# Performance work log

Hardware: AMD Instinct MI355X
Metric: run time of the kernel (lower is better)

## Reference

```python
"""Hybrid bidirectional encoder layer: parallel windowed-GQA-with-sink branch and dilated sliding-window attention branch merged by per-channel sigmoid gates, then a squared-ReLU MLP, with a final RMSNorm.

Inputs:  x_prompt (BATCH, SEQ, D_MODEL), x_sample (DEC_BATCH, DEC_SEQ, D_MODEL), plus weights.
Outputs: (y_prompt (BATCH, SEQ, D_MODEL), y_sample (DEC_BATCH, DEC_SEQ, D_MODEL)).
A shared T5 relative-position bias table (REL_BUCKETS, A_HEADS + B_HEADS) is added to the logits of both attention branches.
"""
import jax, jax.numpy as jnp
from jax import lax
import numpy as np

D_MODEL = 1024
BATCH = 8
SEQ = 2048
DEPTH = 1
DEC_BATCH = 8
DEC_SEQ = 8192

HEAD_DIM = 64
A_HEADS = 8
A_KV_HEADS = 2
A_WINDOW = 128
B_GROUPS = ((128, 1), (512, 4), (2048, 16))
B_HEADS_PER_GROUP = 4
B_HEADS = B_HEADS_PER_GROUP * len(B_GROUPS)
N_BIAS_HEADS = A_HEADS + B_HEADS
REL_BUCKETS = 32
REL_MAX_DISTANCE = 1024
D_FF = 4 * D_MODEL
A_Q = A_HEADS * HEAD_DIM
A_KV = A_KV_HEADS * HEAD_DIM
B_W = B_HEADS * HEAD_DIM
B_OUT = B_HEADS_PER_GROUP * HEAD_DIM
IN_COLS = A_Q + 2 * A_KV + 3 * B_W + 2 * D_MODEL
RMS_EPS = 1e-6
NEG_INF = -1e30


def _rmsnorm(x, g):
    x32 = x.astype(jnp.float32)
    y = x32 * lax.rsqrt(jnp.mean(x32 * x32, axis=-1, keepdims=True) + RMS_EPS)
    return (y * g.astype(jnp.float32)).astype(x.dtype)


def _rel_bucket(rel):
    half = REL_BUCKETS // 2
    max_exact = half // 2
    n = np.abs(rel)
    large = max_exact + (np.log(np.maximum(n, 1) / max_exact)
                         / np.log(REL_MAX_DISTANCE / max_exact) * (half - max_exact)).astype(np.int32)
    large = np.minimum(large, half - 1)
    return (np.where(rel > 0, half, 0) + np.where(n < max_exact, n, large)).astype(np.int32)


def _banded_attention(q, k, v, n, dist_scale, bias_table, sink):
    b, L, H, dh = q.shape
    G = k.shape[2]
    r = H // G
    nb = -(-L // n)
    Lp = nb * n
    qb = jnp.pad(q, ((0, 0), (0, Lp - L), (0, 0), (0, 0))).reshape(b, nb, n, G, r, dh)
    kv_pad = ((0, 0), (n, Lp - L + n), (0, 0), (0, 0))
    kp = jnp.pad(k, kv_pad).reshape(b, nb + 2, n, G, dh)
    vp = jnp.pad(v, kv_pad).reshape(b, nb + 2, n, G, dh)
    kb = jnp.concatenate([kp[:, :-2], kp[:, 1:-1], kp[:, 2:]], axis=2)
    vb = jnp.concatenate([vp[:, :-2], vp[:, 1:-1], vp[:, 2:]], axis=2)
    s = jnp.einsum('bnqgrd,bnkgd->bngrqk', qb, kb).astype(jnp.float32) * (dh ** -0.5)
    rel = np.arange(3 * n)[None, :] - n - np.arange(n)[:, None]
    bias = bias_table.astype(jnp.float32)[_rel_bucket(rel * dist_scale)]
    bias = jnp.transpose(bias.reshape(n, 3 * n, G, r), (2, 3, 0, 1))
    kpos = np.arange(nb)[:, None] * n + np.arange(3 * n)[None, :] - n
    valid = (np.abs(rel) <= n)[None] & ((kpos >= 0) & (kpos < L))[:, None, :]
    logits = jnp.where(valid[None, :, None, None], s + bias, NEG_INF)
    m = jnp.max(logits, axis=-1)
    if sink is not None:
        sink_r = sink.astype(jnp.float32).reshape(G, r)[..., None]
        m = jnp.maximum(m, sink_r)
    p = jnp.exp(logits - m[..., None])
    denom = jnp.sum(p, axis=-1)
    if sink is not None:
        denom = denom + jnp.exp(sink_r - m)
    o = jnp.einsum('bngrqk,bnkgd->bnqgrd', p.astype(vb.dtype), vb).astype(jnp.float32)
    o = o / jnp.transpose(denom, (0, 1, 4, 2, 3))[..., None]
    o = o.reshape(b, Lp, H, dh)[:, :L].astype(q.dtype)
    lse = jnp.transpose(m + jnp.log(denom), (0, 1, 4, 2, 3)).reshape(b, Lp, H)[:, :L]
    return o, lse


def _to_residues(t, dil):
    b, S = t.shape[:2]
    t = jnp.moveaxis(t.reshape((b, S // dil, dil) + t.shape[2:]), 2, 1)
    return t.reshape((b * dil, S // dil) + t.shape[3:])


def _from_residues(t, dil):
    bd, L = t.shape[:2]
    t = jnp.moveaxis(t.reshape((bd // dil, dil, L) + t.shape[2:]), 1, 2)
    return t.reshape((bd // dil, L * dil) + t.shape[3:])


def _dilated_mixture(q, k, v, bias_b):
    b, S, _, dh = q.shape
    outs, lses = [], []
    for gi, (window, dil) in enumerate(B_GROUPS):
        hs = slice(gi * B_HEADS_PER_GROUP, (gi + 1) * B_HEADS_PER_GROUP)
        o, lse = _banded_attention(_to_residues(q[:, :, hs], dil), _to_residues(k[:, :, hs], dil),
                                   _to_residues(v[:, :, hs], dil), window // (2 * dil), dil,
                                   bias_b[:, hs], None)
        outs.append(_from_residues(o, dil))
        lses.append(_from_residues(lse, dil))
    alpha = jax.nn.softmax(jnp.stack(lses), axis=0)
    o = jnp.sum(alpha[..., None] * jnp.stack(outs).astype(jnp.float32), axis=0)
    return o.astype(q.dtype).reshape(b, S, B_OUT)


def _layer(x, rel_bias, g_mix, w_in, b_gate, w_branch_a, w_branch_b, w_out, sink, g_mlp, w_up, w_down):
    b, S, _ = x.shape
    h = _rmsnorm(x, g_mix)
    z = h @ w_in
    o1 = A_Q
    o2 = o1 + A_KV
    o3 = o2 + A_KV
    o4 = o3 + B_W
    o5 = o4 + B_W
    o6 = o5 + B_W
    qa = z[..., :o1].reshape(b, S, A_HEADS, HEAD_DIM)
    ka = z[..., o1:o2].reshape(b, S, A_KV_HEADS, HEAD_DIM)
    va = z[..., o2:o3].reshape(b, S, A_KV_HEADS, HEAD_DIM)
    qb = z[..., o3:o4].reshape(b, S, B_HEADS, HEAD_DIM)
    kb = z[..., o4:o5].reshape(b, S, B_HEADS, HEAD_DIM)
    vb = z[..., o5:o6].reshape(b, S, B_HEADS, HEAD_DIM)
    gates = jax.nn.sigmoid((z[..., o6:] + b_gate).astype(jnp.float32)).astype(x.dtype)
    gates = gates.reshape(b, S, 2, D_MODEL)
    o_a, _ = _banded_attention(qa, ka, va, A_WINDOW, 1, rel_bias[:, :A_HEADS], sink)
    o_b = _dilated_mixture(qb, kb, vb, rel_bias[:, A_HEADS:])
    merged = gates[:, :, 0] * (o_a.reshape(b, S, A_Q) @ w_branch_a) + gates[:, :, 1] * (o_b @ w_branch_b)
    x = x + merged @ w_out
    h = _rmsnorm(x, g_mlp)
    return x + jnp.square(jax.nn.relu(h @ w_up)) @ w_down


def _encoder(x, rel_bias, g_mix, w_in, b_gate, w_branch_a, w_branch_b, w_out, attn_sink, g_mlp, w_up, w_down, g_final):
    for l in range(DEPTH):
        x = _layer(x, rel_bias, g_mix[l], w_in[l], b_gate[l], w_branch_a[l], w_branch_b[l], w_out[l],
                   attn_sink[l], g_mlp[l], w_up[l], w_down[l])
    return _rmsnorm(x, g_final)


def setup_inputs(seed: int = 0) -> dict:
    key = jax.random.key(seed)
    ks = jax.random.split(key, 14)

    def nrm(k, shape, scale):
        return scale * jax.random.normal(k, shape, jnp.float32)

    return {
        'x_prompt': nrm(ks[0], (BATCH, SEQ, D_MODEL), 1.0),
        'x_sample': nrm(ks[1], (DEC_BATCH, DEC_SEQ, D_MODEL), 1.0),
        'rel_bias': nrm(ks[2], (REL_BUCKETS, N_BIAS_HEADS), 0.5),
        'g_mix': 1.0 + nrm(ks[3], (DEPTH, D_MODEL), 0.05),
        'w_in': nrm(ks[4], (DEPTH, D_MODEL, IN_COLS), D_MODEL ** -0.5),
        'b_gate': nrm(ks[5], (DEPTH, 2 * D_MODEL), 0.1),
        'w_branch_a': nrm(ks[6], (DEPTH, A_Q, D_MODEL), A_Q ** -0.5),
        'w_branch_b': nrm(ks[7], (DEPTH, B_OUT, D_MODEL), B_OUT ** -0.5),
        'w_out': nrm(ks[8], (DEPTH, D_MODEL, D_MODEL), D_MODEL ** -0.5),
        'attn_sink': nrm(ks[9], (DEPTH, A_HEADS), 0.5),
        'g_mlp': 1.0 + nrm(ks[10], (DEPTH, D_MODEL), 0.05),
        'w_up': nrm(ks[11], (DEPTH, D_MODEL, D_FF), D_MODEL ** -0.5),
        'w_down': nrm(ks[12], (DEPTH, D_FF, D_MODEL), D_FF ** -0.5),
        'g_final': 1.0 + nrm(ks[13], (D_MODEL,), 0.05),
    }


def reference(x_prompt, x_sample, rel_bias, g_mix, w_in, b_gate, w_branch_a, w_branch_b, w_out,
              attn_sink, g_mlp, w_up, w_down, g_final):
    y_prompt = _encoder(x_prompt, rel_bias, g_mix, w_in, b_gate, w_branch_a, w_branch_b, w_out,
                        attn_sink, g_mlp, w_up, w_down, g_final)
    y_sample = _encoder(x_sample, rel_bias, g_mix, w_in, b_gate, w_branch_a, w_branch_b, w_out,
                        attn_sink, g_mlp, w_up, w_down, g_final)
    return (y_prompt, y_sample)
```

## Files before the change

### kernel.hip

```cpp
#include <hip/hip_runtime.h>
#include <hip/hip_cooperative_groups.h>
#include <cstdio>
#include <cstdint>
namespace cg = cooperative_groups;
namespace pg8 {
#define PG8_LAS __attribute__((address_space(3)))
typedef unsigned short bf16_t;
typedef short bf16x8 __attribute__((ext_vector_type(8)));
typedef float f32x4 __attribute__((ext_vector_type(4)));
typedef unsigned u32x4 __attribute__((ext_vector_type(4)));
constexpr int BM = 256, BK = 64, HALF = 128, HTB = HALF * BK * 2  , STAGE_BYTES = 8 * HTB, NXCD = 8, WGM = 8;

__host__ __device__ __forceinline__ int lds_byte(int r, int c) { const int st = (r >> 4) * 2 + (c >> 5), rr = r & 15, cc = c & 31, ob = rr * 64 + cc * 2; return st * 1024 + (ob ^ (((ob >> 9) & 1) << 5)); }
__host__ __device__ __forceinline__ void stage_rc(int b, int& R, int& C) { const int st = b / 1024, sb = b % 1024, swz = sb ^ (((sb >> 9) & 1) << 5); R = (st >> 1) * 16 + swz / 64; C = (st & 1) * 32 + (swz % 64) / 2; }
__host__ __device__ __forceinline__ int perm32(int rho) { const int n = rho >> 4, i = rho & 15; return 8 * (i >> 2) + 4 * n + (i & 3); }

struct Unit { int pm, pn; };
struct Gemm { const bf16_t* A; const bf16_t* Bt; int M, N, K; int scale_b = 0x7F7F7F7F; };

struct StaticOrder {
    int nM, nN, nwg, G, c;
    __host__ __device__ void init(int M, int N, int G_, int c_) { nM = M / BM; nN = N / BM; nwg = nM * nN; G = G_; c = c_; }
    __host__ __device__ bool next(int i, Unit& u) const {
        const long L = (long)i * G + c; if (L >= nwg) return false;
// ... 215 lines not shown
            for (int bj = 0; bj < 2; ++bj)
#pragma unroll
                for (int n = 0; n < 2; ++n) bv[bj][n] = *(const f32x4*)(bgate + col0 + bj * HALF + 4 * n);
#pragma unroll
            for (int ai = 0; ai < 2; ++ai)
#pragma unroll
                for (int m = 0; m < 4; ++m) { unsigned char* rowp = (unsigned char*)Gt + (size_t)(row0 + ai * HALF + m * 16) * GC + col0;
#pragma unroll
                    for (int bj = 0; bj < 2; ++bj) { f32x4 v0 = acc[ai][bj][m][0] * 0.03125f + bv[bj][0], v1 = acc[ai][bj][m][1] * 0.03125f + bv[bj][1];
                        unsigned q[8];
#pragma unroll
                        for (int e = 0; e < 4; ++e) { q[e] = (unsigned)__builtin_rintf(255.f * __builtin_amdgcn_rcpf(1.f + __builtin_amdgcn_exp2f(-LOG2E * v0[e]))); q[4 + e] = (unsigned)__builtin_rintf(255.f * __builtin_amdgcn_rcpf(1.f + __builtin_amdgcn_exp2f(-LOG2E * v1[e]))); }
                        u32x2g w; w.x = q[0] | (q[1] << 8) | (q[2] << 16) | (q[3] << 24); w.y = q[4] | (q[5] << 8) | (q[6] << 16) | (q[7] << 24);
                        *(u32x2g*)(rowp + bj * HALF) = w; } }
        } else {
            const int seqL = (u.pm * BM < TP) ? 2048 : 8192, lsh = (u.pm * BM < TP) ? 11 : 13;
#pragma unroll
            for (int bj = 0; bj < 2; ++bj) {
                const int hslot = (u.pn * BM + bj * HALF + wc * 32) >> 6; const int within = (wc & 1) * 32 + 8 * fq;
                int dsh = 0; if (hslot >= 12) { const int gi = ((hslot - 12) % 12) >> 2; dsh = gi == 0 ? 0 : (gi == 1 ? 2 : 4); }
                bf16_t* hb = Z + (size_t)hslot * TT * 64 + within;
#pragma unroll
                for (int ai = 0; ai < 2; ++ai)
#pragma unroll
                    for (int m = 0; m < 4; ++m) { const int r = row0 + ai * HALF + m * 16; const int rr = r - TP * (r >= TP ? 1 : 0); const int seq0 = r - (rr & (seqL - 1)); const int t = rr & (seqL - 1);
                        const int pos = seq0 + ((t & ((1 << dsh) - 1)) << (lsh - dsh)) + (t >> dsh);
                        const f32x4 v0 = acc[ai][bj][m][0] * 0.03125f, v1 = acc[ai][bj][m][1] * 0.03125f;
                        u32x4 w; w.x = cvt_pk_bf16(v0[0], v0[1]); w.y = cvt_pk_bf16(v0[2], v0[3]); w.z = cvt_pk_bf16(v1[0], v1[1]); w.w = cvt_pk_bf16(v1[2], v1[3]);
                        *(u32x4*)(hb + (size_t)pos * 64) = w; } }
        }
    }
};
struct EpiGate2 {
    static constexpr bool PERM = true, AFTER_DRAIN = false; static constexpr int MID_T = 8;
    bf16_t* O; const unsigned char* Gt;
    __device__ __forceinline__ void mid(f32x4 (&acc)[2][2][4][2], const Unit& u, int wr, int wc, int fr, int fq) const {
        asm volatile("" : "+v"(fr), "+v"(fq));
        const int row0 = u.pm * BM + wr * 64 + fr, col0 = u.pn * BM + wc * 32 + 8 * fq;
#pragma unroll
        for (int ai = 0; ai < 2; ++ai)
#pragma unroll
            for (int m = 0; m < 4; ++m) { const size_t r = (size_t)(row0 + ai * HALF + m * 16);
#pragma unroll
                for (int bj = 0; bj < 2; ++bj) {
                    const u32x2g a = *(const u32x2g*)(Gt + r * GC + col0 + bj * HALF), b = *(const u32x2g*)(Gt + r * GC + DM + col0 + bj * HALF);
                    f32x4 v0 = acc[ai][bj][m][0], v1 = acc[ai][bj][m][1];
#define G2R(aw, bw, sh) ((float)(((aw) >> (sh)) & 0xffu) * __builtin_amdgcn_rcpf(fmaxf((float)(((bw) >> (sh)) & 0xffu), 0.5f)))
                    v0[0] *= G2R(a.x, b.x, 0); v0[1] *= G2R(a.x, b.x, 8); v0[2] *= G2R(a.x, b.x, 16); v0[3] *= G2R(a.x, b.x, 24);
                    v1[0] *= G2R(a.y, b.y, 0); v1[1] *= G2R(a.y, b.y, 8); v1[2] *= G2R(a.y, b.y, 16); v1[3] *= G2R(a.y, b.y, 24);
#undef G2R
                    acc[ai][bj][m][0] = v0; acc[ai][bj][m][1] = v1; }
                asm volatile("" ::: "memory"); }
    }
    __device__ __forceinline__ void operator()(const f32x4 (&acc)[2][2][4][2], const Unit& u, int wr, int wc, int fr, int fq) const {
        asm volatile("" : "+v"(fr), "+v"(fq));
        const int row0 = u.pm * BM + wr * 64 + fr, col0 = u.pn * BM + wc * 32 + 8 * fq;
#pragma unroll
        for (int ai = 0; ai < 2; ++ai)
#pragma unroll
            for (int m = 0; m < 4; ++m) { const size_t r = (size_t)(row0 + ai * HALF + m * 16);
#pragma unroll
                for (int bj = 0; bj < 2; ++bj) {
                    const u32x2g b = *(const u32x2g*)(Gt + r * GC + DM + col0 + bj * HALF);
                    f32x4 v0 = acc[ai][bj][m][0], v1 = acc[ai][bj][m][1];
#define G2B(bw, sh) fmaxf((float)(((bw) >> (sh)) & 0xffu), 0.5f)
                    v0[0] *= G2B(b.x, 0); v0[1] *= G2B(b.x, 8); v0[2] *= G2B(b.x, 16); v0[3] *= G2B(b.x, 24);
                    v1[0] *= G2B(b.y, 0); v1[1] *= G2B(b.y, 8); v1[2] *= G2B(b.y, 16); v1[3] *= G2B(b.y, 24);
#undef G2B
                    u32x2g w; w.x = pk4_fp8g(v0[0] * 16.f, v0[1] * 16.f, v0[2] * 16.f, v0[3] * 16.f); w.y = pk4_fp8g(v1[0] * 16.f, v1[1] * 16.f, v1[2] * 16.f, v1[3] * 16.f);
                    *(u32x2g*)((unsigned char*)O + r * DM + col0 + bj * HALF) = w; }
                asm volatile("" ::: "memory"); }
    }
};
template <bool WB> struct EpiRes {
    static constexpr bool PERM = true, AFTER_DRAIN = false; static constexpr int MID_T = 0;
    const float* xp; const float* xs;
    float* out; bf16_t* xb; float* ssq; float ascale;
    __device__ __forceinline__ void operator()(const f32x4 (&acc)[2][2][4][2], const Unit& u, int wr, int wc, int fr, int fq) const {
        { int l_ = (int)(threadIdx.x & 63u); asm volatile("" : "+v"(l_)); fr = l_ & 15; fq = l_ >> 4; }
        const int row0 = u.pm * BM + wr * 64 + fr, col0 = u.pn * BM + wc * 32 + 8 * fq;
        const float* xbase = (u.pm * BM < TP) ? xp : (xs - (size_t)TP * DM);
#pragma unroll
        for (int ai = 0; ai < 2; ++ai) {
            f32x4 xv[4][2][2];
#pragma unroll
            for (int m = 0; m < 4; ++m)
#pragma unroll
                for (int bj = 0; bj < 2; ++bj) { const size_t off = (size_t)(row0 + ai * HALF + m * 16) * DM + col0 + bj * HALF; xv[m][bj][0] = *(const f32x4*)(xbase + off); xv[m][bj][1] = *(const f32x4*)(xbase + off + 4); }
#pragma unroll
            for (int m = 0; m < 4; ++m) { const size_t r = (size_t)(row0 + ai * HALF + m * 16); float ss = 0.f;
#pragma unroll
                for (int bj = 0; bj < 2; ++bj) { const size_t off = r * DM + col0 + bj * HALF;
                    const f32x4 v0 = acc[ai][bj][m][0] * ascale + xv[m][bj][0], v1 = acc[ai][bj][m][1] * ascale + xv[m][bj][1];
                    if (!WB) { *(f32x4*)(out + off) = v0; *(f32x4*)(out + off + 4) = v1; }
                    if (WB) { u32x4 w; w.x = cvt_pk_bf16(v0[0], v0[1]); w.y = cvt_pk_bf16(v0[2], v0[3]); w.z = cvt_pk_bf16(v1[0], v1[1]); w.w = cvt_pk_bf16(v1[2], v1[3]); *(u32x4*)(xb + off) = w; }
                    ss += (v0[0] * v0[0] + v0[1] * v0[1]) + (v0[2] * v0[2] + v0[3] * v0[3]) + (v1[0] * v1[0] + v1[1] * v1[1]) + (v1[2] * v1[2] + v1[3] * v1[3]); }
                ss += __shfl_xor(ss, 16); ss += __shfl_xor(ss, 32);
                if (fq == 0) ssq[r * 16 + u.pn * 4 + wc] = ss; }
            asm volatile("" ::: "memory"); }
    }
};
struct EpiUp {
// ... 42 lines not shown
        unsigned* pc = cnt + 64 * u.pm;
        if (fr == 0 && fq == 0) __hip_atomic_fetch_add(pc, 1u, __ATOMIC_RELAXED, __HIP_MEMORY_SCOPE_AGENT);
        unsigned seen;
        { unsigned spins = 0;
          while ((seen = (unsigned)__builtin_amdgcn_readfirstlane(__hip_atomic_load(pc, __ATOMIC_RELAXED, __HIP_MEMORY_SCOPE_AGENT))) < 32u) { __builtin_amdgcn_s_sleep(2); if (++spins > (1u << 22)) break; } }
        const unsigned dep0 = seen >> 31;
        f32x4 gv[2][2];
#pragma unroll
        for (int bj = 0; bj < 2; ++bj)
#pragma unroll
            for (int n = 0; n < 2; ++n) gv[bj][n] = *(const f32x4*)(gfin + col0 + bj * HALF + 4 * n);
#pragma unroll
        for (int ai = 0; ai < 2; ++ai)
#pragma unroll
            for (int m = 0; m < 4; ++m) { const size_t r = (size_t)(row0 + ai * HALF + m * 16);
                const float* pp = ssq + r * 16 + 4 * fq + dep0;
                const float q0 = __hip_atomic_load(pp + 0, __ATOMIC_RELAXED, __HIP_MEMORY_SCOPE_AGENT), q1 = __hip_atomic_load(pp + 1, __ATOMIC_RELAXED, __HIP_MEMORY_SCOPE_AGENT),
                            q2 = __hip_atomic_load(pp + 2, __ATOMIC_RELAXED, __HIP_MEMORY_SCOPE_AGENT), q3 = __hip_atomic_load(pp + 3, __ATOMIC_RELAXED, __HIP_MEMORY_SCOPE_AGENT);
                float tot = (q0 + q1) + (q2 + q3); tot += __shfl_xor(tot, 16); tot += __shfl_xor(tot, 32);
                const float rs = __builtin_amdgcn_rsqf(tot * (1.f / DM) + RMS_EPS);
#pragma unroll
                for (int bj = 0; bj < 2; ++bj) { const size_t off = r * DM + col0 + bj * HALF;
                    *(f32x4*)(out + off) = acc[ai][bj][m][0] * rs * gv[bj][0]; *(f32x4*)(out + off + 4) = acc[ai][bj][m][1] * rs * gv[bj][1]; } }
    }
};
}

__device__ __forceinline__ float wave_sum(float v) {
#pragma unroll
    for (int o = 1; o < 64; o <<= 1) v += __shfl_xor(v, o);
    return v;
}
__device__ __forceinline__ unsigned pk4_fp8(float a, float b, float c, float d) { int r = __builtin_amdgcn_cvt_pk_fp8_f32(a, b, 0, false); r = __builtin_amdgcn_cvt_pk_fp8_f32(c, d, r, true); return (unsigned)r; }
__device__ __forceinline__ void p0_transpose_item_fp8(const float* W, int K, int N, unsigned char* WT, LAS float* scr, int item, int lane, float sscale) {
    const int nblk = N / 32, kb = item / nblk, nb = item % nblk, k0 = 64 * kb, n0 = 32 * nb;
#pragma unroll 8
    for (int i = 0; i < 32; ++i) { const int kk = 2 * i + (lane >> 5); scr[kk * 33 + (lane & 31)] = W[(size_t)(k0 + kk) * N + n0 + (lane & 31)] * sscale; }
    asm volatile("s_waitcnt lgkmcnt(0)" ::: "memory");
    const int c = lane & 7;
#pragma unroll
    for (int j = 0; j < 4; ++j) { const int n = (lane >> 3) + 8 * j; const LAS float* s = scr + (8 * c) * 33 + n;
        v2u o; o.x = pk4_fp8(s[0 * 33], s[1 * 33], s[2 * 33], s[3 * 33]); o.y = pk4_fp8(s[4 * 33], s[5 * 33], s[6 * 33], s[7 * 33]);
        *(v2u*)(WT + (size_t)(n0 + n) * K + k0 + 8 * c) = o; }
    asm volatile("s_waitcnt lgkmcnt(0)" ::: "memory");
}
__device__ __forceinline__ void p0_transpose_item(const float* W, int K, int N, bf16* WT, const float* kscale, LAS float* scr, int item, int lane, float sscale = 1.f, int ld = 0, int koff = 0) {
    if (ld == 0) ld = K;
    const int nblk = N / 32, kb = item / nblk, nb = item % nblk, k0 = 64 * kb, n0 = 32 * nb;
#pragma unroll 8
    for (int i = 0; i < 32; ++i) { const int kk = 2 * i + (lane >> 5); float v = W[(size_t)(k0 + kk) * N + n0 + (lane & 31)] * sscale; if (kscale) v *= kscale[k0 + kk]; scr[kk * 33 + (lane & 31)] = v; }
    asm volatile("s_waitcnt lgkmcnt(0)" ::: "memory");
    const int c = lane & 7;
#pragma unroll
    for (int j = 0; j < 4; ++j) { const int n = (lane >> 3) + 8 * j; const LAS float* s = scr + (8 * c) * 33 + n;
        v4u o; o.x = cvtpk(s[0 * 33], s[1 * 33]); o.y = cvtpk(s[2 * 33], s[3 * 33]); o.z = cvtpk(s[4 * 33], s[5 * 33]); o.w = cvtpk(s[6 * 33], s[7 * 33]);
        *(v4u*)(WT + (size_t)(n0 + n) * ld + koff + k0 + 8 * c) = o; }
    asm volatile("s_waitcnt lgkmcnt(0)" ::: "memory");
}

namespace att {
constexpr int KRS = 144, VRS = 160, NKS_MAX = 384, TBL = 640;
constexpr int L_K = 0, L_V = NKS_MAX * KRS, L_T = L_V + NKS_MAX * VRS, L_PM = L_T + 4 * TBL * 4, L_END = L_PM + 2 * NKS_MAX * 4;
static_assert(L_END <= RING_BYTES, "attention LDS");
constexpr int NITEM_A = (TT / 128) * 2, NITEM_B = (TT / 256) * 12;

__device__ __forceinline__ int rel_bucket(int rel) {
    const int n = rel < 0 ? -rel : rel; int b;
    if (n < 8) b = n; else if (n < 15) b = 8; else if (n < 27) b = 9; else if (n < 50) b = 10; else if (n < 91) b = 11; else if (n < 166) b = 12; else if (n < 305) b = 13; else if (n < 559) b = 14; else b = 15;
    return b + (rel > 0 ? 16 : 0);
}
__device__ __forceinline__ s16x4 vtr(LAS const unsigned char* p) { return __builtin_bit_cast(s16x4, __builtin_amdgcn_ds_read_tr16_b64_v4i16((LAS s16x4*)p)); }

template <int NCH, bool IS_A>
__device__ __forceinline__ void attn_task(LAS const unsigned char* ldsK, LAS const unsigned char* ldsV, LAS const float* tbl, LAS const float* pm, int kstart,
                                          bf16x8& qf0, bf16x8& qf1, const bf16* nq, bool has_nq, int qrel, float sink2, bf16* orow, float* lsep, int qi, int g, int abl = 0) {
    constexpr int NT = 2 * NCH;
// ... 37 lines not shown
    m = fmaxf(m, __shfl_xor(m, 16)); m = fmaxf(m, __shfl_xor(m, 32));
    if (IS_A) m = fmaxf(m, sink2);
    float sum = 0.f;
#pragma unroll
    for (int t = 0; t < NT; ++t)
#pragma unroll
        for (int r = 0; r < 4; ++r) { const float p = __builtin_amdgcn_exp2f(s[t][r] - m); s[t][r] = p; sum += p; }
    sum += __shfl_xor(sum, 16); sum += __shfl_xor(sum, 32);
    if (IS_A) sum += __builtin_amdgcn_exp2f(sink2 - m);
    const float inv = __builtin_amdgcn_rcpf(sum);
    f32x4 o[4];
#pragma unroll
    for (int d = 0; d < 4; ++d) o[d] = (f32x4){0.f, 0.f, 0.f, 0.f};
    LAS const unsigned char* vp = ldsV + (kstart + 4 * g + (qi >> 2)) * VRS + (qi & 3) * 8;
    {
        s16x4 vl[2][4], vh[2][4];
#pragma unroll
        for (int d = 0; d < 4; ++d) { vl[0][d] = vtr(vp + d * 32); vh[0][d] = vtr(vp + 16 * VRS + d * 32); }
#pragma unroll
        for (int c = 0; c < NCH; ++c) { const int b = c & 1;
            if (c + 1 < NCH) {
#pragma unroll
                for (int d = 0; d < 4; ++d) { vl[b ^ 1][d] = vtr(vp + (32 * (c + 1)) * VRS + d * 32); vh[b ^ 1][d] = vtr(vp + (32 * (c + 1) + 16) * VRS + d * 32); } }
            v4u pw; pw.x = cvtpk(s[2 * c][0], s[2 * c][1]); pw.y = cvtpk(s[2 * c][2], s[2 * c][3]); pw.z = cvtpk(s[2 * c + 1][0], s[2 * c + 1][1]); pw.w = cvtpk(s[2 * c + 1][2], s[2 * c + 1][3]);
            const bf16x8 pb = __builtin_bit_cast(bf16x8, pw);
            __builtin_amdgcn_sched_barrier(0);
#pragma unroll
            for (int d = 0; d < 4; ++d) { const s16x4 lo = vl[b][d], hi = vh[b][d];
                const bf16x8 va = (bf16x8){lo[0], lo[1], lo[2], lo[3], hi[0], hi[1], hi[2], hi[3]};
                o[d] = __builtin_amdgcn_mfma_f32_16x16x32_bf16(va, pb, o[d], 0, 0, 0); }
            __builtin_amdgcn_sched_barrier(0);
        }
    }
#pragma unroll
    for (int d = 0; d < 4; ++d) { v2u w; w.x = cvtpk(o[d][0] * inv, o[d][1] * inv); w.y = cvtpk(o[d][2] * inv, o[d][3] * inv); if (!(abl & 1) || w.x == 0x12345678u) *(v2u*)(orow + 16 * d + 4 * g) = w; }
    if (!IS_A) { if (g == 0 && !(abl & 1)) *lsep = m + __builtin_log2f(sum); }
}

struct Item { int isA, seq0, j0, Lr, Lre, dil, res, hs, pair;
    __device__ __forceinline__ int n() const { return isA ? 128 : 64; }
    __device__ __forceinline__ int nh() const { return isA ? 4 : 1; }
    __device__ __forceinline__ int kslot() const { return isA ? 8 + hs : 24 + hs; }
    __device__ __forceinline__ int vslot() const { return isA ? 10 + hs : 36 + hs; }
    __device__ __forceinline__ int qslot0() const { return isA ? hs * 4 : 12 + hs; }
    __device__ __forceinline__ int bcol0() const { return isA ? hs * 4 : 8 + hs; }
    __device__ __forceinline__ int key() const { return isA ? hs : 2 + hs; }
};
__device__ __forceinline__ Item decode(int k, int na0, int nA, int nb0) {
    Item I; int tok0;
    if (k < nA) { const int ia = na0 + k; I.isA = 1; I.hs = ia / (TT / 128); tok0 = (ia % (TT / 128)) * 128; I.dil = 1; }
    else { const int ib = nb0 + (k - nA); I.hs = ib / (TT / 256); I.isA = 0; const int gi = I.hs >> 2; tok0 = (ib % (TT / 256)) * 256; I.dil = gi == 0 ? 1 : (gi == 1 ? 4 : 16); }
    int L;
    if (tok0 < TP) { L = 2048; I.seq0 = (tok0 / 2048) * 2048; } else { L = 8192; I.seq0 = TP + ((tok0 - TP) / 8192) * 8192; }
    I.res = 0; I.j0 = tok0 - I.seq0; I.Lr = L; I.Lre = L; I.pair = 0;
    if (!I.isA) { I.Lr = L / I.dil; const int blk = (tok0 - I.seq0) / 256;
        if (I.Lr >= 256) { const int bpr = I.Lr / 256; I.res = blk / bpr; I.j0 = (blk % bpr) * 256; I.Lre = I.Lr; }
        else { I.res = 2 * blk; I.j0 = 0; I.Lre = 2 * I.Lr; I.pair = 1; } }
    return I;
}

__device__ __forceinline__ void attn_phase(LAS unsigned char* lds, const bf16* Z, const float* rel_bias, const float* sink, bf16* OA, bf16* OBG, float* LSE, int abl = 0) {
    int tid_l = threadIdx.x; asm volatile("" : "+v"(tid_l));
    const int tid = tid_l, lane = tid & 63, wave = __builtin_amdgcn_readfirstlane(tid >> 6), qi = lane & 15, g = lane >> 4;
    LAS unsigned char* ldsK = lds + L_K; LAS unsigned char* ldsV = lds + L_V; LAS float* tbl = (LAS float*)(lds + L_T); LAS float* pmt = (LAS float*)(lds + L_PM);
    const int G = gridDim.x, bx = blockIdx.x;
    const int na0 = (int)((long)bx * NITEM_A / G), nA = (int)((long)(bx + 1) * NITEM_A / G) - na0;
    const int nb0 = (int)((long)bx * NITEM_B / G), nB = (int)((long)(bx + 1) * NITEM_B / G) - nb0;
    const int nloc = nA + nB, r0 = tid >> 3, ch = tid & 7;
// ... 3 lines not shown
    if (nloc <= 0) return;
    Item cur = decode(0, na0, nA, nb0), nxt = cur;
#define ATT_QT(I, i_) ((I).isA ? ((wave * 4 + (i_)) & 7) : (wave * 2 + (i_)))
#define ATT_QPTR(I, i_) (Z + ((size_t)((I).qslot0() + ((I).isA ? ((wave * 4 + (i_)) >> 3) : 0)) * TT + (I).seq0 + (I).res * (I).Lr + (I).j0 + 16 * ATT_QT(I, i_) + qi) * 64)
    bf16x8 q0, q1;
    { const bf16* qp = ATT_QPTR(cur, 0); q0 = *(const bf16x8*)(qp + g * 8); q1 = *(const bf16x8*)(qp + 32 + g * 8); }
    asm volatile("" ::: "memory");
    ATT_ISSUE(cur);
    int tkey = -1;
    for (int k = 0; k < nloc; ++k) {
        __syncthreads();
#pragma unroll
        for (int i = 0; i < 6; ++i) { const int row = r0 + 64 * i; *(LAS v4u*)(ldsK + row * KRS + ch * 16) = pk[i]; *(LAS v4u*)(ldsV + row * VRS + ch * 16) = pv[i];
            if (ch == 0) { const unsigned kp = (unsigned)(cur.j0 - cur.n() + row); const float ninf = -__builtin_inff();
                pmt[row] = (kp < (unsigned)(cur.pair ? cur.Lr : cur.Lre)) ? 0.f : ninf;
                pmt[NKS_MAX + row] = (cur.pair ? (kp - (unsigned)cur.Lr < (unsigned)cur.Lr) : (kp < (unsigned)cur.Lre)) ? 0.f : ninf; } }
        if (cur.key() != tkey) { tkey = cur.key();
            for (int i = tid; i < cur.nh() * TBL; i += 512) { const int h = i / TBL, rel = i % TBL - TBL / 2; const int ar = rel < 0 ? -rel : rel;
                tbl[i] = (ar <= cur.n()) ? rel_bias[rel_bucket(rel * cur.dil) * 20 + cur.bcol0() + h] * LOG2E : -__builtin_inff(); } }
        __syncthreads();
        const bool more = (k + 1 < nloc);
        if (more) { nxt = decode(k + 1, na0, nA, nb0); ATT_ISSUE(nxt); }
        asm volatile("" ::: "memory");
        const int ntask = cur.isA ? 4 : 2;
#ifdef ATT_DEPHASE
        if (wave >= 4) { if (cur.isA) __builtin_amdgcn_s_sleep(ATT_DEPHASE); else __builtin_amdgcn_s_sleep((ATT_DEPHASE * 5) / 8); }
#endif
#pragma unroll 1
        for (int i = 0; i < ntask; ++i) {
            const int qt = ATT_QT(cur, i); const bool lastt = (i + 1 == ntask);
            const bf16* nq = lastt ? ATT_QPTR(nxt, 0) : ATT_QPTR(cur, i + 1);
            const bool has_nq = !lastt || more;
            if (cur.isA) { const int h = (wave * 4 + i) >> 3, habs = cur.hs * 4 + h; const int qtok = cur.seq0 + cur.j0 + 16 * qt + qi; const int ks = qt < 6 ? 16 * qt : 96;
                attn_task<9, true>(ldsK, ldsV, tbl + h * TBL, pmt, ks, q0, q1, nq, has_nq, cur.n() + 16 * qt + qi, sink[habs] * LOG2E, OA + (size_t)qtok * 768 + habs * 64, nullptr, qi, g, abl);
            } else { const int jj = cur.j0 + 16 * qt + qi; const int jr = cur.pair ? (jj & (cur.Lr - 1)) : jj, rs = cur.res + (cur.pair ? (jj / cur.Lr) : 0);
                const int qtok = cur.seq0 + jr * cur.dil + rs; const int ks = qt < 14 ? 16 * qt : 224;
                attn_task<5, false>(ldsK, ldsV, tbl, pmt + (qt >> 3) * NKS_MAX, ks, q0, q1, nq, has_nq, cur.n() + 16 * qt + qi, 0.f, OBG + ((size_t)(cur.hs >> 2) * TT + qtok) * 256 + (cur.hs & 3) * 64, LSE + ((size_t)(cur.hs >> 2) * TT + qtok) * 4 + (cur.hs & 3), qi, g, abl);
            }
        }
        cur = nxt;
    }
    __syncthreads();
#undef ATT_ISSUE
#undef ATT_QPTR
#undef ATT_QT
}
}

#ifndef ABL_P2
#define ABL_P2 0
#endif
#ifndef REP_P0
#define REP_P0 1
#endif
#ifndef REP_P2B
#define REP_P2B 1
#endif
#ifndef REP_P3
#define REP_P3 1
#endif
#ifndef REP_P1
#define REP_P1 1
#endif
#ifndef REP_P2
#define REP_P2 1
#endif
#ifndef REP_P4
// ... 16 lines not shown
    }
    __syncthreads();
}
#define GSYNC() do { ++bar_n; grid_barrier(bar_ctr, bar_n * (unsigned)G); } while (0)
struct Args { const float* in[14]; float* out; unsigned char* ws; };

__global__ void __launch_bounds__(512, 2) mk_fwd(Args a) {
    extern __shared__ __attribute__((aligned(16))) unsigned char lds_raw[];
    LAS unsigned char* lds = (LAS unsigned char*)lds_raw;
    cg::grid_group grid = cg::this_grid();
    const int tid = threadIdx.x, lane = tid & 63, wave = __builtin_amdgcn_readfirstlane(tid >> 6);
    const int G = gridDim.x, bx = blockIdx.x;
    const float* x_p = a.in[0]; const float* x_s = a.in[1]; const float* rel_bias = a.in[2]; const float* g_mix = a.in[3]; const float* w_in = a.in[4]; const float* b_gate = a.in[5];
    const float* w_a = a.in[6]; const float* w_b = a.in[7]; const float* w_out = a.in[8]; const float* sink = a.in[9]; const float* g_mlp = a.in[10]; const float* w_up = a.in[11]; const float* w_dn = a.in[12]; const float* g_fin = a.in[13];
    unsigned char* ws = a.ws; float* out = a.out;
    bf16* Win_t = (bf16*)(ws + WS_WIN); bf16* Wa_t = (bf16*)(ws + WS_WA); bf16* Wb_t = (bf16*)(ws + WS_WB); bf16* Wout_t = (bf16*)(ws + WS_WOUT); bf16* Wup_t = (bf16*)(ws + WS_WUP); bf16* Wdn_t = (bf16*)(ws + WS_WDN);
    float* SSQ1 = (float*)(ws + WS_SSQ1); float* SSQ2 = (float*)(ws + WS_SSQ2);
    bf16* XN = (bf16*)(ws + WS_XN); bf16* OA = (bf16*)(ws + WS_OA); bf16* OB = (bf16*)(ws + WS_OB); bf16* X1B = (bf16*)(ws + WS_X1B);
    bf16* Zb = (bf16*)(ws + WS_Z); bf16* MRG = (bf16*)(ws + WS_MRG); bf16* Hb = (bf16*)(ws + WS_H); bf16* Gt = (bf16*)(ws + WS_G);
    bf16* OBG = (bf16*)((unsigned char*)out + DO_OBG); float* LSE = (float*)((unsigned char*)out + DO_LSE);
    grid.sync();
    const int gw = bx * 8 + wave, NGW = G * 8;
    unsigned* bar_ctr = (unsigned*)ws; unsigned bar_n = 0;
    const unsigned my_xcc = (unsigned)__builtin_amdgcn_s_getreg((3 << 11) | 20) & 0xFu;
    if (tid == 0) *(LAS unsigned*)(lds + RING_BYTES + 64) = __hip_atomic_fetch_add(bar_ctr + 512 + 64 * (my_xcc & 7u), 1u, __ATOMIC_RELAXED, __HIP_MEMORY_SCOPE_AGENT);

    for (int rep0 = 0; rep0 < REP_P0; ++rep0) {
        LAS float* scr = (LAS float*)(lds + wave * 16384);
        constexpr int I_IN = (DM / 64) * (NIN / 32), I_A = (512 / 64) * (DM / 32), I_B = (256 / 64) * (DM / 32), I_O = (DM / 64) * (DM / 32), I_U = (DM / 64) * (DFF / 32), I_D = (DFF / 64) * (DM / 32);
        constexpr int NIT = I_IN + I_A + I_B + I_O + I_U + I_D;
        for (int it = gw; it < NIT; it += NGW) {
            int r = it;
            if (r < I_IN) { p0_transpose_item_fp8(w_in, DM, NIN, (unsigned char*)Win_t, scr, r, lane, 32.f); continue; } r -= I_IN;
            if (r < I_A) { p0_transpose_item(w_a, 512, DM, Wa_t, nullptr, scr, r, lane, 1.f / 255.f, 768, 0); continue; }     r -= I_A;
            if (r < I_B) { p0_transpose_item(w_b, 256, DM, Wa_t, nullptr, scr, r, lane, 1.f / 255.f, 768, 512); continue; }     r -= I_B;
            if (r < I_O) { p0_transpose_item_fp8(w_out, DM, DM, (unsigned char*)Wout_t, scr, r, lane, 32.f); continue; } r -= I_O;
            if (r < I_U) { p0_transpose_item(w_up, DM, DFF, Wup_t, g_mlp, scr, r, lane); continue; } r -= I_U;
            p0_transpose_item(w_dn, DFF, DM, Wdn_t, nullptr, scr, r, lane);
        }
        f32x4 gv[4];
#pragma unroll
        for (int j = 0; j < 4; ++j) gv[j] = ((const f32x4*)g_mix)[lane + 64 * j];
        for (int m = gw; m < TT; m += 2 * NGW) {
            const int m2 = m + NGW; const bool has2 = m2 < TT;
            const float* xrow = (m < TP) ? x_p + (size_t)m * DM : x_s + (size_t)(m - TP) * DM;
            const float* xrow2 = has2 ? ((m2 < TP) ? x_p + (size_t)m2 * DM : x_s + (size_t)(m2 - TP) * DM) : xrow;
            const f32x4* xr = (const f32x4*)xrow + lane; const f32x4* xr2 = (const f32x4*)xrow2 + lane; f32x4 v[4], w2[4]; float s2 = 0.f, t2 = 0.f;
#pragma unroll
            for (int j = 0; j < 4; ++j) { v[j] = xr[64 * j]; w2[j] = xr2[64 * j]; }
#pragma unroll
            for (int j = 0; j < 4; ++j) { s2 += (v[j].x * v[j].x + v[j].y * v[j].y) + (v[j].z * v[j].z + v[j].w * v[j].w); t2 += (w2[j].x * w2[j].x + w2[j].y * w2[j].y) + (w2[j].z * w2[j].z + w2[j].w * w2[j].w); }
            const float rs = __builtin_amdgcn_rsqf(wave_sum(s2) * (1.f / DM) + RMS_EPS), rt = __builtin_amdgcn_rsqf(wave_sum(t2) * (1.f / DM) + RMS_EPS);
            unsigned* o8 = (unsigned*)((unsigned char*)XN + (size_t)m * DM) + lane;
#pragma unroll
            for (int j = 0; j < 4; ++j) o8[64 * j] = pk4_fp8(v[j].x * rs * gv[j].x, v[j].y * rs * gv[j].y, v[j].z * rs * gv[j].z, v[j].w * rs * gv[j].w);
            if (has2) { unsigned* p8 = (unsigned*)((unsigned char*)XN + (size_t)m2 * DM) + lane;
#pragma unroll
                for (int j = 0; j < 4; ++j) p8[64 * j] = pk4_fp8(w2[j].x * rt * gv[j].x, w2[j].y * rt * gv[j].y, w2[j].z * rt * gv[j].z, w2[j].w * rt * gv[j].w); }
        }
    }
    GSYNC();
    int vbx = bx;
    { LAS int* vslot = (LAS int*)(lds + RING_BYTES);
      if (threadIdx.x == 0) { const unsigned my_rank = *(LAS unsigned*)(lds + RING_BYTES + 64); bool ok = (G % 8 == 0) && (my_xcc < 8u);
          for (int j = 0; j < 8; ++j) ok = ok && (__hip_atomic_load(bar_ctr + 512 + 64 * j, __ATOMIC_RELAXED, __HIP_MEMORY_SCOPE_AGENT) == (unsigned)(G / 8));
          *vslot = ok ? (int)(my_rank * 8u + my_xcc) : bx; }
      __syncthreads(); vbx = __builtin_amdgcn_readfirstlane(*vslot); }
#ifndef NO_P1
#ifdef STAGGER
    if ((bx & 7) >= 4) { for (int z_ = 0; z_ < STAGGER; ++z_) __builtin_amdgcn_s_sleep(127); }
#endif
    for (int rep = 0; rep < REP_P1; ++rep) { pg8::Gemm g{XN, Win_t, TT, NIN, DM / 2, 0x7F7F7F7F}; pg8::StaticOrder S; S.init(TT, NIN, G, vbx); pg8::EpiIn E{Zb, Gt, b_gate};
      pg8::gemm_phase<pg8::EpiIn, pg8::StaticOrder, true, true, true>(lds, g, S, E); }
#endif
    GSYNC();
#ifndef NO_P2
    for (int rep = 0; rep < REP_P2; ++rep) att::attn_phase(lds, Zb, rel_bias, sink, OA, OBG, LSE, rep ? ABL_P2 : 0);
#endif
    GSYNC();
#ifndef NO_P2B
#ifdef EXTRA_BAR
    for (int e_ = 0; e_ < EXTRA_BAR; ++e_) GSYNC();
#endif
    for (int repb = 0; repb < REP_P2B; ++repb)
    for (unsigned idx = (unsigned)bx * 512u + (unsigned)threadIdx.x; idx < (unsigned)TT * 32u; idx += (unsigned)G * 512u) {
        const size_t tok = idx >> 5; const int part = (int)(idx & 31u), hh = part >> 3;
        const float l0 = LSE[tok * 4 + hh], l1 = LSE[((size_t)TT + tok) * 4 + hh], l2 = LSE[((size_t)2 * TT + tok) * 4 + hh];
        const float mx = fmaxf(l0, fmaxf(l1, l2)); float w0 = __builtin_amdgcn_exp2f(l0 - mx), w1 = __builtin_amdgcn_exp2f(l1 - mx), w2 = __builtin_amdgcn_exp2f(l2 - mx);
        const float inv = 1.f / (w0 + w1 + w2); w0 *= inv; w1 *= inv; w2 *= inv;
        const v4u a0 = *(const v4u*)(OBG + tok * 256 + part * 8), a1 = *(const v4u*)(OBG + ((size_t)TT + tok) * 256 + part * 8), a2 = *(const v4u*)(OBG + ((size_t)2 * TT + tok) * 256 + part * 8);
        v4u o;
        o.x = cvtpk(w0 * bf_lo(a0.x) + w1 * bf_lo(a1.x) + w2 * bf_lo(a2.x), w0 * bf_hi(a0.x) + w1 * bf_hi(a1.x) + w2 * bf_hi(a2.x));
        o.y = cvtpk(w0 * bf_lo(a0.y) + w1 * bf_lo(a1.y) + w2 * bf_lo(a2.y), w0 * bf_hi(a0.y) + w1 * bf_hi(a1.y) + w2 * bf_hi(a2.y));
        o.z = cvtpk(w0 * bf_lo(a0.z) + w1 * bf_lo(a1.z) + w2 * bf_lo(a2.z), w0 * bf_hi(a0.z) + w1 * bf_hi(a1.z) + w2 * bf_hi(a2.z));
        o.w = cvtpk(w0 * bf_lo(a0.w) + w1 * bf_lo(a1.w) + w2 * bf_lo(a2.w), w0 * bf_hi(a0.w) + w1 * bf_hi(a1.w) + w2 * bf_hi(a2.w));
        *(v4u*)(OA + tok * 768 + 512 + part * 8) = o;
    }
#endif
    GSYNC();
#ifndef NO_P3
    { pg8::Gemm g{OA, Wa_t, TT, DM, 768}; pg8::StaticOrder S; S.init(TT, DM, G, vbx); pg8::EpiGate2 E{MRG, (const unsigned char*)Gt};
      pg8::gemm_phase<pg8::EpiGate2, pg8::StaticOrder, true, true>(lds, g, S, E); }
#endif
    GSYNC();
#ifndef NO_P4
    for (int rep = 0; rep < REP_P4; ++rep) { pg8::Gemm g{MRG, Wout_t, TT, DM, DM / 2}; pg8::StaticOrder S; S.init(TT, DM, G, vbx); pg8::EpiRes<true> E{x_p, x_s, out, X1B, SSQ1, 1.f / 512.f};
      pg8::gemm_phase<pg8::EpiRes<true>, pg8::StaticOrder, true, true, true>(lds, g, S, E); }
#endif
    GSYNC();
#ifndef NO_P5
#ifdef STAGGER
    if ((bx & 7) >= 4) { for (int z_ = 0; z_ < STAGGER; ++z_) __builtin_amdgcn_s_sleep(127); }
#endif
    for (int rep = 0; rep < REP_P5; ++rep) { pg8::Gemm g{X1B, Wup_t, TT, DFF, DM}; pg8::StaticOrder S; S.init(TT, DFF, G, vbx); pg8::EpiUp E{Hb, SSQ1};
      pg8::gemm_phase<pg8::EpiUp, pg8::StaticOrder, true, true>(lds, g, S, E); }
#endif
    GSYNC();
#ifndef NO_P6
    { pg8::Gemm g{Hb, Wdn_t, TT, DM, DFF}; pg8::StaticOrder S; S.init(TT, DM, G, vbx); pg8::EpiFinal E{out, X1B, SSQ2, bar_ctr + 1024, g_fin};
      pg8::gemm_phase<pg8::EpiFinal, pg8::StaticOrder, true, true>(lds, g, S, E); }
#endif
}

extern "C" void kernel_launch(void* const* d_in, const int* in_sizes, int n_in, void* d_out, int out_size, void* d_ws, size_t ws_size, hipStream_t stream) {
    static int grid = 0;
    if (grid == 0) {
        if (n_in != 14 || ws_size < WS_END || out_size != TT * DM) { fprintf(stderr, "kernel_launch: unexpected shapes (n_in %d, ws %zu, out %d)\n", n_in, ws_size, out_size); grid = -1; return; }
        int dev = 0, cus = 0, per_cu = 0;
        hipGetDevice(&dev); hipDeviceGetAttribute(&cus, hipDeviceAttributeMultiprocessorCount, dev);
        if (hipFuncSetAttribute((const void*)mk_fwd, hipFuncAttributeMaxDynamicSharedMemorySize, LDS_BYTES) != hipSuccess) { fprintf(stderr, "kernel_launch: hipFuncSetAttribute failed\n"); grid = -1; return; }
        if (hipOccupancyMaxActiveBlocksPerMultiprocessor(&per_cu, (const void*)mk_fwd, 512, LDS_BYTES) != hipSuccess || per_cu < 1) { fprintf(stderr, "kernel_launch: occupancy query failed (%d)\n", per_cu); (void)hipGetLastError(); per_cu = 1; }
        grid = cus * per_cu;
        if (grid != 256) fprintf(stderr, "kernel_launch: grid %d != 256: the fused final-norm exchange assumes 256 workgroups (waits are bounded, results would be wrong)\n", grid);
    }
    if (grid < 0) return;
// ... 9 lines not shown
```

Before: 2.537 ms.

## Switch branch-merge GEMM inputs and weights from bf16 to fp8

```diff
diff --git a/kernel.hip b/kernel.hip
--- a/kernel.hip
+++ b/kernel.hip
@@ -271,7 +271,7 @@
     }
 };
 struct EpiGate2 {
-    static constexpr bool PERM = true, AFTER_DRAIN = false; static constexpr int MID_T = 8;
+    static constexpr bool PERM = true, AFTER_DRAIN = false; static constexpr int MID_T = 4;
     bf16_t* O; const unsigned char* Gt;
     __device__ __forceinline__ void mid(f32x4 (&acc)[2][2][4][2], const Unit& u, int wr, int wc, int fr, int fq) const {
         asm volatile("" : "+v"(fr), "+v"(fq));
@@ -302,11 +302,11 @@
                 for (int bj = 0; bj < 2; ++bj) {
                     const u32x2g b = *(const u32x2g*)(Gt + r * GC + DM + col0 + bj * HALF);
                     f32x4 v0 = acc[ai][bj][m][0], v1 = acc[ai][bj][m][1];
-#define G2B(bw, sh) fmaxf((float)(((bw) >> (sh)) & 0xffu), 0.5f)
+#define G2B(bw, sh) (fmaxf((float)(((bw) >> (sh)) & 0xffu), 0.5f) * (1.f / 2040.f))
                     v0[0] *= G2B(b.x, 0); v0[1] *= G2B(b.x, 8); v0[2] *= G2B(b.x, 16); v0[3] *= G2B(b.x, 24);
                     v1[0] *= G2B(b.y, 0); v1[1] *= G2B(b.y, 8); v1[2] *= G2B(b.y, 16); v1[3] *= G2B(b.y, 24);
 #undef G2B
-                    u32x2g w; w.x = pk4_fp8g(v0[0] * 16.f, v0[1] * 16.f, v0[2] * 16.f, v0[3] * 16.f); w.y = pk4_fp8g(v1[0] * 16.f, v1[1] * 16.f, v1[2] * 16.f, v1[3] * 16.f);
+                    u32x2g w; w.x = pk4_fp8g(v0[0], v0[1], v0[2], v0[3]); w.y = pk4_fp8g(v1[0], v1[1], v1[2], v1[3]);
                     *(u32x2g*)((unsigned char*)O + r * DM + col0 + bj * HALF) = w; }
                 asm volatile("" ::: "memory"); }
     }
@@ -415,7 +415,8 @@
     return v;
 }
 __device__ __forceinline__ unsigned pk4_fp8(float a, float b, float c, float d) { int r = __builtin_amdgcn_cvt_pk_fp8_f32(a, b, 0, false); r = __builtin_amdgcn_cvt_pk_fp8_f32(c, d, r, true); return (unsigned)r; }
-__device__ __forceinline__ void p0_transpose_item_fp8(const float* W, int K, int N, unsigned char* WT, LAS float* scr, int item, int lane, float sscale) {
+__device__ __forceinline__ void p0_transpose_item_fp8(const float* W, int K, int N, unsigned char* WT, LAS float* scr, int item, int lane, float sscale, int ld = 0, int koff = 0) {
+    if (ld == 0) ld = K;
     const int nblk = N / 32, kb = item / nblk, nb = item % nblk, k0 = 64 * kb, n0 = 32 * nb;
 #pragma unroll 8
     for (int i = 0; i < 32; ++i) { const int kk = 2 * i + (lane >> 5); scr[kk * 33 + (lane & 31)] = W[(size_t)(k0 + kk) * N + n0 + (lane & 31)] * sscale; }
@@ -424,7 +425,7 @@
 #pragma unroll
     for (int j = 0; j < 4; ++j) { const int n = (lane >> 3) + 8 * j; const LAS float* s = scr + (8 * c) * 33 + n;
         v2u o; o.x = pk4_fp8(s[0 * 33], s[1 * 33], s[2 * 33], s[3 * 33]); o.y = pk4_fp8(s[4 * 33], s[5 * 33], s[6 * 33], s[7 * 33]);
-        *(v2u*)(WT + (size_t)(n0 + n) * K + k0 + 8 * c) = o; }
+        *(v2u*)(WT + (size_t)(n0 + n) * ld + koff + k0 + 8 * c) = o; }
     asm volatile("s_waitcnt lgkmcnt(0)" ::: "memory");
 }
 __device__ __forceinline__ void p0_transpose_item(const float* W, int K, int N, bf16* WT, const float* kscale, LAS float* scr, int item, int lane, float sscale = 1.f, int ld = 0, int koff = 0) {
@@ -528,8 +529,12 @@
             __builtin_amdgcn_sched_barrier(0);
         }
     }
-#pragma unroll
-    for (int d = 0; d < 4; ++d) { v2u w; w.x = cvtpk(o[d][0] * inv, o[d][1] * inv); w.y = cvtpk(o[d][2] * inv, o[d][3] * inv); if (!(abl & 1) || w.x == 0x12345678u) *(v2u*)(orow + 16 * d + 4 * g) = w; }
+    if (IS_A) { const float i8 = inv * 8.f;
+#pragma unroll
+        for (int d = 0; d < 4; ++d) *(unsigned*)((unsigned char*)orow + 16 * d + 4 * g) = pk4_fp8(o[d][0] * i8, o[d][1] * i8, o[d][2] * i8, o[d][3] * i8);
+    } else {
+#pragma unroll
+        for (int d = 0; d < 4; ++d) { v2u w; w.x = cvtpk(o[d][0] * inv, o[d][1] * inv); w.y = cvtpk(o[d][2] * inv, o[d][3] * inv); if (!(abl & 1) || w.x == 0x12345678u) *(v2u*)(orow + 16 * d + 4 * g) = w; } }
     if (!IS_A) { if (g == 0 && !(abl & 1)) *lsep = m + __builtin_log2f(sum); }
 }
 
@@ -599,7 +604,7 @@
             const bf16* nq = lastt ? ATT_QPTR(nxt, 0) : ATT_QPTR(cur, i + 1);
             const bool has_nq = !lastt || more;
             if (cur.isA) { const int h = (wave * 4 + i) >> 3, habs = cur.hs * 4 + h; const int qtok = cur.seq0 + cur.j0 + 16 * qt + qi; const int ks = qt < 6 ? 16 * qt : 96;
-                attn_task<9, true>(ldsK, ldsV, tbl + h * TBL, pmt, ks, q0, q1, nq, has_nq, cur.n() + 16 * qt + qi, sink[habs] * LOG2E, OA + (size_t)qtok * 768 + habs * 64, nullptr, qi, g, abl);
+                attn_task<9, true>(ldsK, ldsV, tbl + h * TBL, pmt, ks, q0, q1, nq, has_nq, cur.n() + 16 * qt + qi, sink[habs] * LOG2E, (bf16*)((unsigned char*)OA + (size_t)qtok * 768 + habs * 64), nullptr, qi, g, abl);
             } else { const int jj = cur.j0 + 16 * qt + qi; const int jr = cur.pair ? (jj & (cur.Lr - 1)) : jj, rs = cur.res + (cur.pair ? (jj / cur.Lr) : 0);
                 const int qtok = cur.seq0 + jr * cur.dil + rs; const int ks = qt < 14 ? 16 * qt : 224;
                 attn_task<5, false>(ldsK, ldsV, tbl, pmt + (qt >> 3) * NKS_MAX, ks, q0, q1, nq, has_nq, cur.n() + 16 * qt + qi, 0.f, OBG + ((size_t)(cur.hs >> 2) * TT + qtok) * 256 + (cur.hs & 3) * 64, LSE + ((size_t)(cur.hs >> 2) * TT + qtok) * 4 + (cur.hs & 3), qi, g, abl);
@@ -682,8 +687,8 @@
         for (int it = gw; it < NIT; it += NGW) {
             int r = it;
             if (r < I_IN) { p0_transpose_item_fp8(w_in, DM, NIN, (unsigned char*)Win_t, scr, r, lane, 32.f); continue; } r -= I_IN;
-            if (r < I_A) { p0_transpose_item(w_a, 512, DM, Wa_t, nullptr, scr, r, lane, 1.f / 255.f, 768, 0); continue; }     r -= I_A;
-            if (r < I_B) { p0_transpose_item(w_b, 256, DM, Wa_t, nullptr, scr, r, lane, 1.f / 255.f, 768, 512); continue; }     r -= I_B;
+            if (r < I_A) { p0_transpose_item_fp8(w_a, 512, DM, (unsigned char*)Wa_t, scr, r, lane, 16.f, 768, 0); continue; }     r -= I_A;
+            if (r < I_B) { p0_transpose_item_fp8(w_b, 256, DM, (unsigned char*)Wa_t, scr, r, lane, 16.f, 768, 512); continue; }     r -= I_B;
             if (r < I_O) { p0_transpose_item_fp8(w_out, DM, DM, (unsigned char*)Wout_t, scr, r, lane, 32.f); continue; } r -= I_O;
             if (r < I_U) { p0_transpose_item(w_up, DM, DFF, Wup_t, g_mlp, scr, r, lane); continue; } r -= I_U;
             p0_transpose_item(w_dn, DFF, DM, Wdn_t, nullptr, scr, r, lane);
@@ -739,18 +744,17 @@
         const float mx = fmaxf(l0, fmaxf(l1, l2)); float w0 = __builtin_amdgcn_exp2f(l0 - mx), w1 = __builtin_amdgcn_exp2f(l1 - mx), w2 = __builtin_amdgcn_exp2f(l2 - mx);
         const float inv = 1.f / (w0 + w1 + w2); w0 *= inv; w1 *= inv; w2 *= inv;
         const v4u a0 = *(const v4u*)(OBG + tok * 256 + part * 8), a1 = *(const v4u*)(OBG + ((size_t)TT + tok) * 256 + part * 8), a2 = *(const v4u*)(OBG + ((size_t)2 * TT + tok) * 256 + part * 8);
-        v4u o;
-        o.x = cvtpk(w0 * bf_lo(a0.x) + w1 * bf_lo(a1.x) + w2 * bf_lo(a2.x), w0 * bf_hi(a0.x) + w1 * bf_hi(a1.x) + w2 * bf_hi(a2.x));
-        o.y = cvtpk(w0 * bf_lo(a0.y) + w1 * bf_lo(a1.y) + w2 * bf_lo(a2.y), w0 * bf_hi(a0.y) + w1 * bf_hi(a1.y) + w2 * bf_hi(a2.y));
-        o.z = cvtpk(w0 * bf_lo(a0.z) + w1 * bf_lo(a1.z) + w2 * bf_lo(a2.z), w0 * bf_hi(a0.z) + w1 * bf_hi(a1.z) + w2 * bf_hi(a2.z));
-        o.w = cvtpk(w0 * bf_lo(a0.w) + w1 * bf_lo(a1.w) + w2 * bf_lo(a2.w), w0 * bf_hi(a0.w) + w1 * bf_hi(a1.w) + w2 * bf_hi(a2.w));
-        *(v4u*)(OA + tok * 768 + 512 + part * 8) = o;
+        w0 *= 8.f; w1 *= 8.f; w2 *= 8.f;
+        v2u o;
+        o.x = pk4_fp8(w0 * bf_lo(a0.x) + w1 * bf_lo(a1.x) + w2 * bf_lo(a2.x), w0 * bf_hi(a0.x) + w1 * bf_hi(a1.x) + w2 * bf_hi(a2.x), w0 * bf_lo(a0.y) + w1 * bf_lo(a1.y) + w2 * bf_lo(a2.y), w0 * bf_hi(a0.y) + w1 * bf_hi(a1.y) + w2 * bf_hi(a2.y));
+        o.y = pk4_fp8(w0 * bf_lo(a0.z) + w1 * bf_lo(a1.z) + w2 * bf_lo(a2.z), w0 * bf_hi(a0.z) + w1 * bf_hi(a1.z) + w2 * bf_hi(a2.z), w0 * bf_lo(a0.w) + w1 * bf_lo(a1.w) + w2 * bf_lo(a2.w), w0 * bf_hi(a0.w) + w1 * bf_hi(a1.w) + w2 * bf_hi(a2.w));
+        *(v2u*)((unsigned char*)OA + tok * 768 + 512 + part * 8) = o;
     }
 #endif
     GSYNC();
 #ifndef NO_P3
-    { pg8::Gemm g{OA, Wa_t, TT, DM, 768}; pg8::StaticOrder S; S.init(TT, DM, G, vbx); pg8::EpiGate2 E{MRG, (const unsigned char*)Gt};
-      pg8::gemm_phase<pg8::EpiGate2, pg8::StaticOrder, true, true>(lds, g, S, E); }
+    { pg8::Gemm g{OA, Wa_t, TT, DM, 768 / 2}; pg8::StaticOrder S; S.init(TT, DM, G, vbx); pg8::EpiGate2 E{MRG, (const unsigned char*)Gt};
+      pg8::gemm_phase<pg8::EpiGate2, pg8::StaticOrder, true, true, true>(lds, g, S, E); }
 #endif
     GSYNC();
 #ifndef NO_P4
```

Result: faster. 2.483 ms (-2.1%).
